# Performance work log

Hardware: AMD Instinct MI355X
Metric: run time of the kernel (lower is better)

Reference implementation:

```python
"""Hybrid diffusion / flow-matching backbone layer over latent tokens with a context prefix.

One trunk layer (DEPTH of them, stacked weights) = two adaLN-modulated residual sub-layers:
  1) parallel token-mixer branches with sigmoid-gated merge (Griffin-style):
     - branch A: multi-head latent attention (DeepSeek-V3 style low-rank q / kv, decoupled
       rotary key with 2-D axial rotary over the latent grid, QK-norm); latent queries attend
       in one softmax to all latent keys + all context keys, context queries attend to context keys.
     - branch B: FNet Fourier mixing: Re(FFT2 over (positions, group channels)) per channel group,
       context and latent as separate sequences, then a linear map.
     One combined input projection feeds both branches and their gates; one output projection.
  2) expert-choice routed SwiGLU mixture of experts (16 experts, capacity factor 2), each
     sample's latent tokens (and each sample's context tokens) routed as their own set.
Inputs:  x (BATCH, SEQ, D_MODEL), c (BATCH, D_MODEL), ctx (BATCH, CTX_LEN, D_MODEL), c_ctx (D_MODEL,)
Output:  latent stream (BATCH, SEQ, D_MODEL)
"""
import jax, jax.numpy as jnp
from jax import lax

D_MODEL = 1024
BATCH = 32
SEQ = 2048
DEPTH = 1

GRID_W = 64
CTX_LEN = 256
MLA_HEADS = 8
QK_NOPE = 64
QK_ROPE = 32
QK_DIM = QK_NOPE + QK_ROPE
V_DIM = 64
Q_LORA = 384
KV_LORA = 256
ROPE_THETA = 10000.0
Q_BLOCK = 128
F_GROUPS = 4
F_GROUP_DIM = 128
D_F = F_GROUPS * F_GROUP_DIM
OFF_Q = 0
OFF_KV = OFF_Q + Q_LORA
OFF_KPE = OFF_KV + KV_LORA
OFF_F = OFF_KPE + QK_ROPE
OFF_GA = OFF_F + D_F
OFF_GB = OFF_GA + D_MODEL
N_IN = OFF_GB + D_MODEL
N_EXPERTS = 16
D_EXPERT = 512
CAPACITY_FACTOR = 2
EPS = 1e-6


def _rms(x, g):
    xf = x.astype(jnp.float32)
    y = xf * lax.rsqrt(jnp.mean(xf * xf, axis=-1, keepdims=True) + EPS)
    return (y * g.astype(jnp.float32)).astype(x.dtype)


def _modulate(h, shift, scale):
    return h * (1.0 + scale) + shift


def _axial_tables(pos_row, pos_col, dtype):
    half = QK_ROPE // 2
    n_freq = half // 2
    inv_freq = 1.0 / (ROPE_THETA ** (jnp.arange(n_freq, dtype=jnp.float32) / n_freq))

    def tab(pos):
        ang = pos.astype(jnp.float32)[:, None] * inv_freq[None, :]
        ang = jnp.concatenate([ang, ang], axis=-1)[None, :, None, :]
        return jnp.cos(ang).astype(dtype), jnp.sin(ang).astype(dtype)

    cr, sr = tab(pos_row)
    cc, scol = tab(pos_col)
    return cr, sr, cc, scol


def _rope_axis(x, cos, sin):
    x1, x2 = jnp.split(x, 2, axis=-1)
    return x * cos + jnp.concatenate([-x2, x1], axis=-1) * sin


def _rope_2d(x, tabs):
    cr, sr, cc, scol = tabs
    xr, xc = jnp.split(x, 2, axis=-1)
    return jnp.concatenate([_rope_axis(xr, cr, sr), _rope_axis(xc, cc, scol)], axis=-1)


def _mla_qkv(p, q_a_g, kv_a_g, w_q_up, w_kv_up, q_g, k_g, tabs):
    """p: combined projection (B, T, N_IN). Returns q, k (B,T,H,QK_DIM), v (B,T,H,V_DIM)."""
    B, T, _ = p.shape
    cq = _rms(p[..., OFF_Q:OFF_KV], q_a_g)
    ckv = _rms(p[..., OFF_KV:OFF_KPE], kv_a_g)
    k_pe = p[..., OFF_KPE:OFF_F]
    q = (cq @ w_q_up).reshape(B, T, MLA_HEADS, QK_DIM)
    kv = (ckv @ w_kv_up).reshape(B, T, MLA_HEADS, QK_NOPE + V_DIM)
    k_nope, v = kv[..., :QK_NOPE], kv[..., QK_NOPE:]
    k = jnp.concatenate([k_nope, jnp.broadcast_to(k_pe[:, :, None, :], (B, T, MLA_HEADS, QK_ROPE))], axis=-1)
    q = _rms(q, q_g)
    k = _rms(k, k_g)
    if tabs is not None:
        q = jnp.concatenate([q[..., :QK_NOPE], _rope_2d(q[..., QK_NOPE:], tabs)], axis=-1)
        k = jnp.concatenate([k[..., :QK_NOPE], _rope_2d(k[..., QK_NOPE:], tabs)], axis=-1)
    return q, k, v


def _attend_dense(q, k, v):
    s = jnp.einsum('bqhd,bkhd->bhqk', q, k, preferred_element_type=jnp.float32) * (QK_DIM ** -0.5)
    pr = jax.nn.softmax(s, axis=-1).astype(v.dtype)
    return jnp.einsum('bhqk,bkhd->bqhd', pr, v)


def _attend_latent(q, k_lat, v_lat, k_ctx, v_ctx):
    """Latent queries: one softmax over all latent keys + all context keys, swept in query blocks."""
    B, T, H, _ = q.shape
    k_all = jnp.concatenate([k_lat, k_ctx], axis=1)
    v_all = jnp.concatenate([v_lat, v_ctx], axis=1)
    nb = T // Q_BLOCK
    qb = jnp.moveaxis(q.reshape(B, nb, Q_BLOCK, H, QK_DIM), 1, 0)
    o = lax.map(lambda qi: _attend_dense(qi, k_all, v_all), qb)
    return jnp.moveaxis(o, 0, 1).reshape(B, T, H * V_DIM)


def _fourier(f):
    """Re(FFT2) over (positions, channels) of each channel group; f (B, T, D_F)."""
    B, T, _ = f.shape
    fg = f.reshape(B, T, F_GROUPS, F_GROUP_DIM).astype(jnp.float32)
    y = jnp.fft.fft2(fg, axes=(1, 3), norm="ortho").real
    return y.reshape(B, T, D_F).astype(f.dtype)


def _expert_choice(h, w_r, w_g, w_u, w_d):
    """Each expert picks its top-C tokens of each sample's set; h (B, T, D)."""
    B, T, D = h.shape
    cap = (CAPACITY_FACTOR * T) // N_EXPERTS
    logits = jnp.einsum('btd,de->bte', h, w_r, preferred_element_type=jnp.float32)
    aff = jax.nn.softmax(logits, axis=-1)
    gate, idx = lax.top_k(jnp.swapaxes(aff, 1, 2), cap)
    xe = jax.vmap(lambda hb, ib: hb[ib])(h, idx)
    a = jnp.einsum('becd,edf->becf', xe, w_g)
    u = jnp.einsum('becd,edf->becf', xe, w_u)
    ye = jnp.einsum('becf,efd->becd', jax.nn.silu(a) * u, w_d) * gate[..., None].astype(h.dtype)
    return jax.vmap(lambda yb, ib: jnp.zeros((T, D), yb.dtype).at[ib.reshape(-1)].add(yb.reshape(-1, D)))(ye, idx)


def _merge(p, attn_o, four_o, w_o_attn, w_fourier, w_out):
    ga = jax.nn.sigmoid(p[..., OFF_GA:OFF_GB])
    gb = jax.nn.sigmoid(p[..., OFF_GB:N_IN])
    return (ga * (attn_o @ w_o_attn) + gb * (four_o @ w_fourier)) @ w_out


def setup_inputs(seed: int = 0) -> dict:
    key = jax.random.key(seed)
    ks = jax.random.split(key, 24)
    L, D = DEPTH, D_MODEL

    def nrm(k, shape, fan_in, mult=1.0):
        return jax.random.normal(k, shape, jnp.float32) * (mult * fan_in ** -0.5)

    def gain(k, shape):
        return 1.0 + 0.02 * jax.random.normal(k, shape, jnp.float32)

    return {
        "x": jax.random.normal(ks[0], (BATCH, SEQ, D), jnp.float32),
        "c": jax.random.normal(ks[1], (BATCH, D), jnp.float32),
        "ctx": jax.random.normal(ks[2], (BATCH, CTX_LEN, D), jnp.float32),
        "c_ctx": 0.5 * jax.random.normal(ks[3], (D,), jnp.float32),
        "w_mod": nrm(ks[4], (L, D, 6 * D), D, 0.5),
        "b_mod": 0.02 * jax.random.normal(ks[5], (L, 6 * D), jnp.float32),
        "norm1_g": gain(ks[6], (L, D)),
        "w_in": nrm(ks[7], (L, D, N_IN), D),
        "q_a_norm_g": gain(ks[8], (L, Q_LORA)),
        "kv_a_norm_g": gain(ks[9], (L, KV_LORA)),
        "w_q_up": nrm(ks[10], (L, Q_LORA, MLA_HEADS * QK_DIM), Q_LORA),
        "w_kv_up": nrm(ks[11], (L, KV_LORA, MLA_HEADS * (QK_NOPE + V_DIM)), KV_LORA),
        "q_norm_g": gain(ks[12], (L, QK_DIM)),
        "k_norm_g": gain(ks[13], (L, QK_DIM)),
        "w_o_attn": nrm(ks[14], (L, MLA_HEADS * V_DIM, D), MLA_HEADS * V_DIM),
        "w_fourier": nrm(ks[15], (L, D_F, D), D_F),
        "w_out": nrm(ks[16], (L, D, D), D),
        "norm2_g": gain(ks[17], (L, D)),
        "w_router": nrm(ks[18], (L, D, N_EXPERTS), D),
        "w_e_gate": nrm(ks[19], (L, N_EXPERTS, D, D_EXPERT), D),
        "w_e_up": nrm(ks[20], (L, N_EXPERTS, D, D_EXPERT), D),
        "w_e_down": nrm(ks[21], (L, N_EXPERTS, D_EXPERT, D), D_EXPERT),
    }


def reference(x, c, ctx, c_ctx, w_mod, b_mod, norm1_g, w_in, q_a_norm_g, kv_a_norm_g,
              w_q_up, w_kv_up, q_norm_g, k_norm_g, w_o_attn, w_fourier, w_out, norm2_g,
              w_router, w_e_gate, w_e_up, w_e_down):
    T = x.shape[1]
    rows = T // GRID_W
    pos_row = jnp.repeat(jnp.arange(rows, dtype=jnp.int32), GRID_W)
    pos_col = jnp.tile(jnp.arange(GRID_W, dtype=jnp.int32), rows)
    tabs = _axial_tables(pos_row, pos_col, x.dtype)
    s_lat = jax.nn.silu(c)
    s_ctx = jax.nn.silu(c_ctx)

    for l in range(DEPTH):
        last = l == DEPTH - 1
        mod_l = (s_lat @ w_mod[l] + b_mod[l])[:, None, :]
        mod_c = s_ctx @ w_mod[l] + b_mod[l]
        sh1, sc1, g1, sh2, sc2, g2 = jnp.split(mod_l, 6, axis=-1)
        csh1, csc1, cg1, csh2, csc2, cg2 = jnp.split(mod_c, 6, axis=-1)

        h = _modulate(_rms(x, norm1_g[l]), sh1, sc1)
        hc = _modulate(_rms(ctx, norm1_g[l]), csh1, csc1)
        p = h @ w_in[l]
        pc = hc @ w_in[l]
        mla_w = (q_a_norm_g[l], kv_a_norm_g[l], w_q_up[l], w_kv_up[l], q_norm_g[l], k_norm_g[l])
        q, k, v = _mla_qkv(p, *mla_w, tabs)
        qc, kc, vc = _mla_qkv(pc, *mla_w, None)
        attn_lat = _attend_latent(q, k, v, kc, vc)
        four_lat = _fourier(p[..., OFF_F:OFF_GA])
        x = x + g1 * _merge(p, attn_lat, four_lat, w_o_attn[l], w_fourier[l], w_out[l])

        if not last:
            B = ctx.shape[0]
            attn_ctx = _attend_dense(qc, kc, vc).reshape(B, CTX_LEN, MLA_HEADS * V_DIM)
            four_ctx = _fourier(pc[..., OFF_F:OFF_GA])
            ctx = ctx + cg1 * _merge(pc, attn_ctx, four_ctx, w_o_attn[l], w_fourier[l], w_out[l])

        moe_w = (w_router[l], w_e_gate[l], w_e_up[l], w_e_down[l])
        h2 = _modulate(_rms(x, norm2_g[l]), sh2, sc2)
        x = x + g2 * _expert_choice(h2, *moe_w)
        if not last:
            hc2 = _modulate(_rms(ctx, norm2_g[l]), csh2, csc2)
            ctx = ctx + cg2 * _expert_choice(hc2, *moe_w)
    return x
```

## Files before the change

kernel.hip:

```cpp
#include <hip/hip_runtime.h>
#include <hip/hip_cooperative_groups.h>
#include <cstdio>
#include <cstring>
#include <cstdint>
namespace cg = cooperative_groups;

#define DI __device__ __forceinline__
typedef unsigned short bf16_t;
typedef short bf16x8 __attribute__((ext_vector_type(8)));
typedef float f32x16 __attribute__((ext_vector_type(16)));
#define MFMA(a, b, c) __builtin_amdgcn_mfma_f32_32x32x16_bf16((a), (b), (c), 0, 0, 0)

constexpr int NB = 32, SEQ = 2048, DM = 1024, NT = NB * SEQ, CTXL = 256, NC = NB * CTXL;
constexpr int NH = 8, QKD = 96, VD = 64, QL = 384, KVL = 256, NKEY = SEQ + CTXL;
constexpr int N_IN = 3232, NINP = 3328;
constexpr int NE = 16, DE = 512, CAP = 256;
constexpr float EPS = 1e-6f;
constexpr int LDQKV = 672, LDCKV = 288;
constexpr int SMEM_BYTES = 73728;

struct TJob {
  const float* src; bf16_t* dst; const float* scale;
  int K, ldS, n_off, n_cnt, dst_row0, mode, batch, tiles_n, tile_start, pad0;
  long src_bstride, dst_bstride;
// ... 3 lines not shown
struct Params {
  const float *x, *c, *ctx, *c_ctx, *w_mod, *b_mod, *norm1_g, *q_norm_g, *k_norm_g, *norm2_g, *w_router;
  float* out;
  bf16_t *WinT, *WqT, *WkvT, *WoT, *WfT, *WoutT, *WguT, *WdT, *chanT, *posM;
  float *ropeTab, *mod;
  bf16_t *h, *pqkv, *pckv, *pf, *pg, *Q, *K, *Vt, *attn_o, *ABt, *four_o, *m, *h2, *hmid;
  float *aff, *gate;
  int* idx;
  int* inv;
  bf16_t* Y;
  TJob jobs[NJOBS];
  int n_ttiles, pad1;
};

typedef float f32x2v __attribute__((ext_vector_type(2)));
typedef __bf16 bf16x2v __attribute__((ext_vector_type(2)));
DI unsigned pk_bf16(float lo, float hi) { f32x2v v = {lo, hi}; bf16x2v b = __builtin_convertvector(v, bf16x2v); return __builtin_bit_cast(unsigned, b); }
DI int tid_() { int t = threadIdx.x; asm volatile("" : "+v"(t)); return t; }
DI float bf_lo(unsigned u) { return __uint_as_float(u << 16); }
DI float bf_hi(unsigned u) { return __uint_as_float(u & 0xffff0000u); }
DI float bf2f(bf16_t b) { return __uint_as_float(((unsigned)b) << 16); }
DI bf16_t f2bf(float f) { return (bf16_t)(pk_bf16(f, 0.f) & 0xffffu); }
DI float sigmoidf_(float x) { return 1.f / (1.f + __expf(-x)); }
DI int crow(int i, int hh) { return (i & 3) + 8 * (i >> 2) + 4 * hh; }
DI float wave_sum(float v) {
#pragma unroll
  for (int o = 32; o >= 1; o >>= 1) v += __shfl_xor(v, o);
  return v;
}
DI f32x16 zero16() { f32x16 z;
#pragma unroll
  for (int i = 0; i < 16; ++i) z[i] = 0.f; return z; }

template <int TM, int TN, int WM, int WN, bool SUMSQ, class AF, class BF>
DI void gemm_core(f32x16 (&acc)[TM][TN], AF arow, BF brow, int K, char* smem, float& sumsq) {
  constexpr int RA = 32 * TM * WM, RB = 32 * TN * WN, NA = RA / 32, NBR = RB / 32;
  constexpr int LDR = 128;
  constexpr int STAGE = (RA + RB) * LDR;
  static_assert(2 * STAGE <= SMEM_BYTES, "smem");
  static_assert(NBR == 4 && (NA == 3 || NA == 4), "loader shape");
  const int t = tid_(), lane = t & 63, w = t >> 6, r = lane & 31, hh = lane >> 5;
  const int wm = w % WM, wn = w / WM;
  const int row0 = t >> 3;
  const int c = (t & 7) ^ ((row0 >> 1) & 7);
  const bf16_t* pa0 = arow(row0) + c * 8; const bf16_t* pa1 = arow(row0 + 32) + c * 8; const bf16_t* pa2 = arow(row0 + 64) + c * 8;
  const bf16_t* pa3 = (NA > 3) ? arow(row0 + 96) + c * 8 : pa2;
  const bf16_t* pb0 = brow(row0) + c * 8; const bf16_t* pb1 = brow(row0 + 32) + c * 8; const bf16_t* pb2 = brow(row0 + 64) + c * 8; const bf16_t* pb3 = brow(row0 + 96) + c * 8;
#define GLDS(gp, lp) __builtin_amdgcn_global_load_lds((const unsigned*)(gp), (__attribute__((address_space(3))) unsigned*)(lp), 16, 0, 0)
#define G_ISSUE(base, ko) do { char* l_ = (base) + t * 16; \
    GLDS(pa0 + (ko), l_); GLDS(pa1 + (ko), l_ + 4096); GLDS(pa2 + (ko), l_ + 8192); if (NA > 3) GLDS(pa3 + (ko), l_ + 12288); \
    char* m_ = l_ + RA * LDR; \
    GLDS(pb0 + (ko), m_); GLDS(pb1 + (ko), m_ + 4096); GLDS(pb2 + (ko), m_ + 8192); GLDS(pb3 + (ko), m_ + 12288); } while (0)
  G_ISSUE(smem, 0);
  __syncthreads();
  const int nk = K >> 6;
  const int sw = (r >> 1) & 7;
  const int aoff = (wm * TM * 32 + r) * LDR, boff = RA * LDR + (wn * TN * 32 + r) * LDR;
  auto compute = [&](const char* cur) {
    const char* As = cur + aoff;
    const char* Bs = cur + boff;
    bf16x8 a0[TM], b0[TN], a1[TM], b1[TN];
#define LOADF(A_, B_, ks) do { const int po_ = (((ks) * 2 + hh) ^ sw) * 16; \
      _Pragma("unroll") for (int tm = 0; tm < TM; ++tm) A_[tm] = *(const bf16x8*)(As + tm * 32 * LDR + po_); \
      _Pragma("unroll") for (int tn = 0; tn < TN; ++tn) B_[tn] = *(const bf16x8*)(Bs + tn * 32 * LDR + po_); } while (0)
#define MMF(A_, B_) do { if (SUMSQ) { uint4 u = __builtin_bit_cast(uint4, B_[0]); \
        float e0 = bf_lo(u.x), e1 = bf_hi(u.x), e2 = bf_lo(u.y), e3 = bf_hi(u.y), e4 = bf_lo(u.z), e5 = bf_hi(u.z), e6 = bf_lo(u.w), e7 = bf_hi(u.w); \
        sumsq += e0 * e0 + e1 * e1 + e2 * e2 + e3 * e3 + e4 * e4 + e5 * e5 + e6 * e6 + e7 * e7; } \
      _Pragma("unroll") for (int tm = 0; tm < TM; ++tm) _Pragma("unroll") for (int tn = 0; tn < TN; ++tn) acc[tm][tn] = MFMA(A_[tm], B_[tn], acc[tm][tn]); } while (0)
    LOADF(a0, b0, 0);
    LOADF(a1, b1, 1);
    MMF(a0, b0);
    LOADF(a0, b0, 2);
    MMF(a1, b1);
    LOADF(a1, b1, 3);
    MMF(a0, b0);
    MMF(a1, b1);
    constexpr int NF = TM + TN, NM = TM * TN;
    __builtin_amdgcn_sched_group_barrier(0x100, NF, 0);
    __builtin_amdgcn_sched_group_barrier(0x100, NF, 0);
    __builtin_amdgcn_sched_group_barrier(0x008, NM, 0);
    __builtin_amdgcn_sched_group_barrier(0x100, NF, 0);
    __builtin_amdgcn_sched_group_barrier(0x008, NM, 0);
    __builtin_amdgcn_sched_group_barrier(0x100, NF, 0);
    __builtin_amdgcn_sched_group_barrier(0x008, NM, 0);
    __builtin_amdgcn_sched_group_barrier(0x008, NM, 0);
  };
  for (int kt = 0; kt < nk - 1; ++kt) {
    G_ISSUE(smem + ((kt + 1) & 1) * STAGE, (kt + 1) * 64);
    __builtin_amdgcn_sched_barrier(0);
    compute(smem + (kt & 1) * STAGE);
    __builtin_amdgcn_sched_barrier(0);
    __syncthreads();
  }
  compute(smem + ((nk - 1) & 1) * STAGE);
  __syncthreads();
}

constexpr int LDT = 272;
template <class F>
DI void stage_tile(const f32x16 (&acc)[2][2], char* tile, F f) {
  const int t = tid_(), lane = t & 63, w = t >> 6, r = lane & 31, hh = lane >> 5;
  const int wm = w & 1, wn = w >> 1;
#pragma unroll
  for (int tm = 0; tm < 2; ++tm)
#pragma unroll
    for (int tn = 0; tn < 2; ++tn) {
      char* d = tile + (wn * 64 + tn * 32 + r) * LDT + (wm * 64 + tm * 32 + 4 * hh) * 2;
#pragma unroll
      for (int q = 0; q < 4; ++q) {
        uint2 o; o.x = pk_bf16(f(acc[tm][tn][4 * q]), f(acc[tm][tn][4 * q + 1])); o.y = pk_bf16(f(acc[tm][tn][4 * q + 2]), f(acc[tm][tn][4 * q + 3]));
        *(uint2*)(d + 16 * q) = o;
      }
    }
}
template <class RF>
DI void copy_tile(const char* tile, RF dst, int nch) {
  const int t = tid_(), ch = t & 15, r0 = t >> 4;
  if (ch < nch) {
#pragma unroll
    for (int i = 0; i < 8; ++i) {
      const int row = r0 + 16 * i;
      const uint4 v = *(const uint4*)(tile + row * LDT + ch * 16);
      *(uint4*)(dst(row) + ch * 8) = v;
    }
  }
}

DI void transpose_tile(const TJob& j, int tile, char* smem) {
// ... 110 lines not shown
          v[q] = (k > 1024) ? 0.f : (part ? ctab[(k * tt - 512) & 2047] : ctab[(k * tt) & 2047]);
        }
        uint4 o; o.x = pk_bf16(v[0], v[1]); o.y = pk_bf16(v[2], v[3]); o.z = pk_bf16(v[4], v[5]); o.w = pk_bf16(v[6], v[7]);
        *(uint4*)(p.posM + (size_t)R * 2048 + c8) = o;
      }
      continue;
    }
    u -= nPos;
    if (u == 0) {
      for (int e = t; e < 256 * 128; e += 256) {
        const int m2 = e >> 7, cc = e & 127, mm = m2 & 127;
        float v = (m2 < 128) ? ctab[(mm * cc * 16) & 2047] : ctab[(mm * cc * 16 - 512) & 2047];
        p.chanT[e] = f2bf(v);
      }
    } else if (u == 1) {
      for (int e = t; e < 64 * 8; e += 256) {
        const int pos = e >> 3, jf = e & 7;
        const float inv = 1.0f / powf(10000.0f, (float)jf / 8.0f);
        const float ang = (float)pos * inv;
        p.ropeTab[e * 2 + 0] = cosf(ang);
        p.ropeTab[e * 2 + 1] = sinf(ang);
      }
    } else {
      uint4 z; z.x = z.y = z.z = z.w = 0u;
      uint4* dp = (uint4*)(p.WinT + (size_t)N_IN * DM);
      for (int e = t; e < (NINP - N_IN) * DM / 8; e += 256) dp[e] = z;
    }
  }
}

DI void phase1(const Params& p) {
  const int t_ = tid_(); const int lane = t_ & 63, w = t_ >> 6;
  const int gw = blockIdx.x * 4 + w, nw = gridDim.x * 4;
  for (int R = gw; R < NT + NC; R += nw) {
    const float* src; const float* md;
    if (R < NT) { src = p.x + (size_t)R * DM; md = p.mod + (R >> 11) * 6144; }
    else { src = p.ctx + (size_t)(R - NT) * DM; md = p.mod + 32 * 6144; }
    float4 v[4]; float ss = 0.f;
#pragma unroll
    for (int i = 0; i < 4; ++i) { v[i] = *(const float4*)(src + lane * 4 + 256 * i); ss += v[i].x * v[i].x + v[i].y * v[i].y + v[i].z * v[i].z + v[i].w * v[i].w; }
    ss = wave_sum(ss);
    const float rr = rsqrtf(ss * (1.f / DM) + EPS);
#pragma unroll
    for (int i = 0; i < 4; ++i) {
      const int d = lane * 4 + 256 * i;
      const float4 g = *(const float4*)(p.norm1_g + d);
      const float4 sh = *(const float4*)(md + d);
      const float4 sc = *(const float4*)(md + 1024 + d);
      const float o0 = v[i].x * rr * g.x * (1.f + sc.x) + sh.x;
      const float o1 = v[i].y * rr * g.y * (1.f + sc.y) + sh.y;
      const float o2 = v[i].z * rr * g.z * (1.f + sc.z) + sh.z;
      const float o3 = v[i].w * rr * g.w * (1.f + sc.w) + sh.w;
      uint2 o; o.x = pk_bf16(o0, o1); o.y = pk_bf16(o2, o3);
      *(uint2*)(p.h + (size_t)R * DM + d) = o;
    }
  }
}

DI void phase2(const Params& p, char* smem) {
  const int t = tid_(), lane = t & 63, w = t >> 6, r = lane & 31, hh = lane >> 5;
  const int wm = w & 1, wn = w >> 1;
  const int xcd = blockIdx.x & 7, jl = blockIdx.x >> 3, nl = gridDim.x >> 3;
  for (int L = jl; L < 1664 + 24; L += nl) {
    int tokTile, ft; const bool lat = L < 1664;
    if (lat) { const int tg = L / 208, rem = L % 208; ft = rem >> 3; tokTile = xcd * 64 + tg * 8 + (rem & 7); }
    else { const int u = L - 1664; tokTile = 512 + xcd * 8 + u / 3; const int q = u % 3; ft = (q == 2) ? 25 : 3 + q; }
    f32x16 acc[2][2];
#pragma unroll
    for (int a = 0; a < 2; ++a)
#pragma unroll
      for (int b = 0; b < 2; ++b) acc[a][b] = zero16();
    const bf16_t* Ab = p.WinT + (size_t)ft * 128 * DM;
    const bf16_t* Bb = p.h + (size_t)tokTile * 128 * DM;
    float dummy = 0.f;
    gemm_core<2, 2, 2, 2, false>(acc, [&](int row) { return Ab + (size_t)row * DM; }, [&](int row) { return Bb + (size_t)row * DM; }, DM, smem, dummy);
    {
      bf16_t* base; int ld, nch = 16; bool sg = false;
      const int tok0 = tokTile * 128;
      if (lat) {
        if (ft < 5) { base = p.pqkv + (size_t)tok0 * LDQKV + ft * 128; ld = LDQKV; }
        else if (ft < 9) { base = p.pf + (size_t)tok0 * 512 + (ft - 5) * 128; ld = 512; }
        else if (ft < 25) { base = p.pg + (size_t)tok0 * 2048 + (ft - 9) * 128; ld = 2048; sg = true; }
        else { base = p.pqkv + (size_t)tok0 * LDQKV + 640; ld = LDQKV; nch = 4; }
      } else {
        const int ct0 = tok0 - NT;
        if (ft < 5) { base = p.pckv + (size_t)ct0 * LDCKV + (ft - 3) * 128; ld = LDCKV; }
        else { base = p.pckv + (size_t)ct0 * LDCKV + 256; ld = LDCKV; nch = 4; }
      }
      if (sg) stage_tile(acc, smem, [](float v) { return sigmoidf_(v); });
      else stage_tile(acc, smem, [](float v) { return v; });
      __syncthreads();
      copy_tile(smem, [&](int row) { return base + (size_t)row * ld; }, nch);
      __syncthreads();
    }
  }
}

DI void rope_pair(float& x1, float& x2, const float* tab) { const float c = tab[0], s = tab[1]; const float a = x1 * c - x2 * s, b = x2 * c + x1 * s; x1 = a; x2 = b; }

DI void phase3(const Params& p, char* smem) {
  const int t = tid_(), lane = t & 63, w = t >> 6, r = lane & 31, hh = lane >> 5;
  const int nKV = 576, nQ = 512, nCh = 512;
  const int xcd = blockIdx.x & 7, jl = blockIdx.x >> 3, nl = gridDim.x >> 3;
  for (int it = jl; it < nKV + nQ + nCh; it += nl) {
    if (it < nKV) {
      const int tl_ = it >> 3, hd = it & 7;
      const bool lat = tl_ < 64;
      const int tokTile = lat ? xcd * 64 + tl_ : 512 + xcd * 8 + (tl_ - 64);
      const bf16_t* Bb; int ldb; const bf16_t* kpeb;
      int b, key0;
      if (lat) { Bb = p.pqkv + (size_t)tokTile * 128 * LDQKV + QL; ldb = LDQKV; kpeb = p.pqkv + (size_t)tokTile * 128 * LDQKV + 640; b = tokTile >> 4; key0 = (tokTile & 15) * 128; }
      else { const int ct = tokTile - 512; Bb = p.pckv + (size_t)ct * 128 * LDCKV; ldb = LDCKV; kpeb = Bb + 256; b = ct >> 1; key0 = SEQ + (ct & 1) * 128; }
      const bf16_t* Ab = p.WkvT + (size_t)hd * 128 * KVL;
      f32x16 acc[4][1];
#pragma unroll
      for (int a = 0; a < 4; ++a) acc[a][0] = zero16();
      float sumsq = 0.f;
      gemm_core<4, 1, 1, 4, true>(acc, [&](int row) { return Ab + (size_t)row * KVL; }, [&](int row) { return Bb + (size_t)row * ldb; }, KVL, smem, sumsq);
      sumsq += __shfl_xor(sumsq, 32);
      const float ra = rsqrtf(sumsq * (1.f / KVL) + EPS);
      const int tl = w * 32 + r;
      const int key = key0 + tl;
      float kp[16];
#pragma unroll
      for (int q = 0; q < 4; ++q) {
        const uint2 u = *(const uint2*)(kpeb + (size_t)tl * ldb + 8 * q + 4 * hh);
        kp[4 * q + 0] = bf_lo(u.x); kp[4 * q + 1] = bf_hi(u.x); kp[4 * q + 2] = bf_lo(u.y); kp[4 * q + 3] = bf_hi(u.y);
      }
      float ss = 0.f;
#pragma unroll
      for (int tm = 0; tm < 4; ++tm)
#pragma unroll
        for (int i = 0; i < 16; ++i) { const float v = acc[tm][0][i] * ra; acc[tm][0][i] = v; if (tm < 2) ss += v * v; }
#pragma unroll
      for (int i = 0; i < 16; ++i) ss += kp[i] * kp[i];
      ss += __shfl_xor(ss, 32);
      const float rk = rsqrtf(ss * (1.f / QKD) + EPS);
#pragma unroll
      for (int i = 0; i < 16; ++i) kp[i] *= rk * p.k_norm_g[64 + crow(i, hh)];
      if (lat) {
        const int pos = key;
        const float* tr = p.ropeTab + ((pos >> 6) * 8 + 4 * hh) * 2;
        const float* tc = p.ropeTab + ((pos & 63) * 8 + 4 * hh) * 2;
#pragma unroll
        for (int i = 0; i < 4; ++i) { rope_pair(kp[i], kp[i + 4], tr + 2 * i); rope_pair(kp[8 + i], kp[12 + i], tc + 2 * i); }
      }
      bf16_t* Kd = p.K + ((size_t)(b * NH + hd) * NKEY + key) * QKD;
#pragma unroll
      for (int tm = 0; tm < 2; ++tm)
#pragma unroll
        for (int q = 0; q < 4; ++q) {
          const int f = tm * 32 + 8 * q + 4 * hh;
          const float4 g = *(const float4*)(p.k_norm_g + f);
          uint2 o; o.x = pk_bf16(acc[tm][0][4 * q] * rk * g.x, acc[tm][0][4 * q + 1] * rk * g.y); o.y = pk_bf16(acc[tm][0][4 * q + 2] * rk * g.z, acc[tm][0][4 * q + 3] * rk * g.w);
          *(uint2*)(Kd + f) = o;
        }
#pragma unroll
      for (int q = 0; q < 4; ++q) {
        uint2 o; o.x = pk_bf16(kp[4 * q], kp[4 * q + 1]); o.y = pk_bf16(kp[4 * q + 2], kp[4 * q + 3]);
        *(uint2*)(Kd + 64 + 8 * q + 4 * hh) = o;
      }
      bf16_t* Vd = p.Vt + (size_t)(b * NH + hd) * VD * NKEY + key;
#pragma unroll
      for (int tm = 2; tm < 4; ++tm)
#pragma unroll
        for (int i = 0; i < 16; ++i) Vd[(size_t)((tm - 2) * 32 + crow(i, hh)) * NKEY] = f2bf(acc[tm][0][i]);
    } else if (it < nKV + nQ) {
      const int u = it - nKV;
      const int tokTile = xcd * 64 + (u >> 3), hd = u & 7;
      const bf16_t* Bb = p.pqkv + (size_t)tokTile * 128 * LDQKV;
      const bf16_t* Ab = p.WqT + (size_t)hd * QKD * QL;
      f32x16 acc[3][1];
#pragma unroll
      for (int a = 0; a < 3; ++a) acc[a][0] = zero16();
      float sumsq = 0.f;
      gemm_core<3, 1, 1, 4, true>(acc, [&](int row) { return Ab + (size_t)row * QL; }, [&](int row) { return Bb + (size_t)row * LDQKV; }, QL, smem, sumsq);
      sumsq += __shfl_xor(sumsq, 32);
      const float ra = rsqrtf(sumsq * (1.f / QL) + EPS);
      const int tl = w * 32 + r;
      const int b = tokTile >> 4, pos = (tokTile & 15) * 128 + tl;
      float ss = 0.f;
#pragma unroll
      for (int tm = 0; tm < 3; ++tm)
#pragma unroll
        for (int i = 0; i < 16; ++i) { const float v = acc[tm][0][i] * ra; acc[tm][0][i] = v; ss += v * v; }
      ss += __shfl_xor(ss, 32);
      const float rh = rsqrtf(ss * (1.f / QKD) + EPS);
#pragma unroll
      for (int tm = 0; tm < 3; ++tm)
#pragma unroll
        for (int q = 0; q < 4; ++q) {
          const float4 g = *(const float4*)(p.q_norm_g + tm * 32 + 8 * q + 4 * hh);
          acc[tm][0][4 * q] *= rh * g.x; acc[tm][0][4 * q + 1] *= rh * g.y; acc[tm][0][4 * q + 2] *= rh * g.z; acc[tm][0][4 * q + 3] *= rh * g.w;
        }
      {
        const float* tr = p.ropeTab + ((pos >> 6) * 8 + 4 * hh) * 2;
        const float* tc = p.ropeTab + ((pos & 63) * 8 + 4 * hh) * 2;
#pragma unroll
        for (int i = 0; i < 4; ++i) {
          float a0 = acc[2][0][i], a1 = acc[2][0][i + 4], c0 = acc[2][0][8 + i], c1 = acc[2][0][12 + i];
          rope_pair(a0, a1, tr + 2 * i); rope_pair(c0, c1, tc + 2 * i);
          acc[2][0][i] = a0; acc[2][0][i + 4] = a1; acc[2][0][8 + i] = c0; acc[2][0][12 + i] = c1;
        }
      }
      const float qs = 0.10206207261596575f * 1.4426950408889634f;
      bf16_t* Qd = p.Q + ((size_t)(b * NH + hd) * SEQ + pos) * QKD;
#pragma unroll
      for (int tm = 0; tm < 3; ++tm)
#pragma unroll
        for (int q = 0; q < 4; ++q) {
          uint2 o; o.x = pk_bf16(acc[tm][0][4 * q] * qs, acc[tm][0][4 * q + 1] * qs); o.y = pk_bf16(acc[tm][0][4 * q + 2] * qs, acc[tm][0][4 * q + 3] * qs);
          *(uint2*)(Qd + tm * 32 + 8 * q + 4 * hh) = o;
        }
    } else {
      const int u = it - nKV - nQ;
      const int ft = u & 1, tt = (u >> 1) & 15, g = (u >> 5) & 3, b = xcd * 4 + (u >> 7);
      const int wm = w & 1, wn = w >> 1;
      const bf16_t* Ab = p.chanT + (size_t)ft * 128 * 128;
      const bf16_t* Bb = p.pf + (size_t)(b * SEQ + tt * 128) * 512 + g * 128;
      f32x16 acc[2][2];
#pragma unroll
      for (int a = 0; a < 2; ++a)
#pragma unroll
        for (int c = 0; c < 2; ++c) acc[a][c] = zero16();
      float dummy = 0.f;
      gemm_core<2, 2, 2, 2, false>(acc, [&](int row) { return Ab + (size_t)row * 128; }, [&](int row) { return Bb + (size_t)row * 512; }, 128, smem, dummy);
#pragma unroll
      for (int tm = 0; tm < 2; ++tm)
#pragma unroll
        for (int tn = 0; tn < 2; ++tn) {
          const int tpos = tt * 128 + wn * 64 + tn * 32 + r;
#pragma unroll
          for (int i = 0; i < 16; ++i) {
            const int mm = wm * 64 + tm * 32 + crow(i, hh);
            p.ABt[((size_t)(b * 512 + g * 128 + mm)) * 4096 + ft * 2048 + tpos] = f2bf(acc[tm][tn][i]);
          }
        }
    }
  }
}

DI void attn_item(const Params& p, int it, char* smem) {
  const int t = tid_(), lane = t & 63, w = t >> 6, r = lane & 31, hh = lane >> 5;
  const int qt = it & 15, bh = it >> 4;
  constexpr int KROW = 208, VROW = 136, KBYTES = 64 * KROW, STAGE = KBYTES + 64 * VROW;
  const bf16_t* Kb = p.K + (size_t)bh * NKEY * QKD;
  const bf16_t* Vb = p.Vt + (size_t)bh * VD * NKEY;
  const int qpos = qt * 128 + w * 32 + r;
  const bf16_t* Qp = p.Q + ((size_t)bh * SEQ + qpos) * QKD + hh * 8;
  bf16x8 qf[6];
#pragma unroll
  for (int c = 0; c < 6; ++c) qf[c] = *(const bf16x8*)(Qp + c * 16);
  f32x16 o[2]; o[0] = zero16(); o[1] = zero16();
  float mrun = -INFINITY, lrun = 0.f;
  const int kid0 = t, kid1 = t + 256, kid2 = t + 512;
  const int kgo0 = (kid0 / 12) * QKD + (kid0 % 12) * 8, kgo1 = (kid1 / 12) * QKD + (kid1 % 12) * 8, kgo2 = (kid2 / 12) * QKD + (kid2 % 12) * 8;
  const int klo0 = (kid0 / 12) * KROW + (kid0 % 12) * 16, klo1 = (kid1 / 12) * KROW + (kid1 % 12) * 16, klo2 = (kid2 / 12) * KROW + (kid2 % 12) * 16;
  const int vid0 = t, vid1 = t + 256;
  const int vgo0 = (vid0 >> 3) * NKEY + (vid0 & 7) * 8, vgo1 = (vid1 >> 3) * NKEY + (vid1 & 7) * 8;
  const int vlo0 = KBYTES + (vid0 >> 3) * VROW + (vid0 & 7) * 16, vlo1 = KBYTES + (vid1 >> 3) * VROW + (vid1 & 7) * 16;
  uint4 rk0, rk1, rk2, rv0, rv1;
  rk0 = *(const uint4*)(Kb + kgo0); rk1 = *(const uint4*)(Kb + kgo1); rk2 = *(const uint4*)(Kb + kgo2);
  rv0 = *(const uint4*)(Vb + vgo0); rv1 = *(const uint4*)(Vb + vgo1);
  __builtin_amdgcn_sched_barrier(0);
#define ATT_STORE(base) do { \
    *(uint4*)((base) + klo0) = rk0; *(uint4*)((base) + klo1) = rk1; *(uint4*)((base) + klo2) = rk2; \
    { uint2* d = (uint2*)((base) + vlo0); d[0] = make_uint2(rv0.x, rv0.y); d[1] = make_uint2(rv0.z, rv0.w); } \
    { uint2* d = (uint2*)((base) + vlo1); d[0] = make_uint2(rv1.x, rv1.y); d[1] = make_uint2(rv1.z, rv1.w); } } while (0)
  ATT_STORE(smem);
  __syncthreads();
// ... 39 lines not shown
        uint4 pu;
        pu.x = pk_bf16(s[t2][8 * s2 + 0], s[t2][8 * s2 + 1]); pu.y = pk_bf16(s[t2][8 * s2 + 2], s[t2][8 * s2 + 3]);
        pu.z = pk_bf16(s[t2][8 * s2 + 4], s[t2][8 * s2 + 5]); pu.w = pk_bf16(s[t2][8 * s2 + 6], s[t2][8 * s2 + 7]);
        const bf16x8 pb = __builtin_bit_cast(bf16x8, pu);
#pragma unroll
        for (int vt = 0; vt < 2; ++vt) {
          const char* vp = cur + KBYTES + (vt * 32 + r) * VROW + (t2 * 32 + 16 * s2 + 4 * hh) * 2;
          const uint2 lo = *(const uint2*)(vp), hi = *(const uint2*)(vp + 16);
          uint4 vu; vu.x = lo.x; vu.y = lo.y; vu.z = hi.x; vu.w = hi.y;
          o[vt] = MFMA(__builtin_bit_cast(bf16x8, vu), pb, o[vt]);
        }
      }
    __builtin_amdgcn_sched_barrier(0);
    if (more) { char* nxt = smem + ((kt + 1) & 1) * STAGE; ATT_STORE(nxt); }
    __syncthreads();
  }
  lrun += __shfl_xor(lrun, 32);
  const float inv = 1.f / lrun;
  const int b = bh >> 3, hd = bh & 7;
  bf16_t* od = p.attn_o + (size_t)(b * SEQ + qpos) * 512 + hd * 64;
#pragma unroll
  for (int vt = 0; vt < 2; ++vt)
#pragma unroll
    for (int q = 0; q < 4; ++q) {
      uint2 ou; ou.x = pk_bf16(o[vt][4 * q] * inv, o[vt][4 * q + 1] * inv); ou.y = pk_bf16(o[vt][4 * q + 2] * inv, o[vt][4 * q + 3] * inv);
      *(uint2*)(od + vt * 32 + 8 * q + 4 * hh) = ou;
    }
}

DI void phase4(const Params& p, char* smem) {
  const int t = tid_(), lane = t & 63, w = t >> 6, r = lane & 31, hh = lane >> 5;
  const int nDft = 144, nAtt = 512;
  const int xcd = blockIdx.x & 7, jl = blockIdx.x >> 3, nl = gridDim.x >> 3;
  for (int it = jl; it < nDft + nAtt; it += nl) {
    if (it < nDft) {
      const int bl = it / 36, rem = it % 36, ct = rem / 9, kt = rem % 9, b = xcd * 4 + bl;
      const int wm = w & 1, wn = w >> 1;
      const bf16_t* Ab = p.ABt + (size_t)(b * 512 + ct * 128) * 4096;
      const bf16_t* Cb = p.posM + (size_t)kt * 128 * 2048;
      const bf16_t* Sb = p.posM + (size_t)(1152 + kt * 128) * 2048;
      f32x16 acc1[2][2], acc2[2][2];
#pragma unroll
      for (int a = 0; a < 2; ++a)
#pragma unroll
        for (int c = 0; c < 2; ++c) { acc1[a][c] = zero16(); acc2[a][c] = zero16(); }
      float dummy = 0.f;
      gemm_core<2, 2, 2, 2, false>(acc1, [&](int row) { return Ab + (size_t)row * 4096; }, [&](int row) { return Cb + (size_t)row * 2048; }, 2048, smem, dummy);
      gemm_core<2, 2, 2, 2, false>(acc2, [&](int row) { return Ab + (size_t)row * 4096 + 2048; }, [&](int row) { return Sb + (size_t)row * 2048; }, 2048, smem, dummy);
      const float sc = 1.f / 512.f;
#pragma unroll
      for (int tm = 0; tm < 2; ++tm)
#pragma unroll
        for (int tn = 0; tn < 2; ++tn) {
          const int kpos = kt * 128 + wn * 64 + tn * 32 + r;
          const int moff = ct * 128 + wm * 64 + tm * 32 + 4 * hh;
          if (kpos <= 1024) {
            bf16_t* d = p.four_o + (size_t)(b * SEQ + kpos) * 512 + moff;
#pragma unroll
            for (int q = 0; q < 4; ++q) {
              uint2 ou; ou.x = pk_bf16((acc1[tm][tn][4 * q] - acc2[tm][tn][4 * q]) * sc, (acc1[tm][tn][4 * q + 1] - acc2[tm][tn][4 * q + 1]) * sc);
              ou.y = pk_bf16((acc1[tm][tn][4 * q + 2] - acc2[tm][tn][4 * q + 2]) * sc, (acc1[tm][tn][4 * q + 3] - acc2[tm][tn][4 * q + 3]) * sc);
              *(uint2*)(d + 8 * q) = ou;
            }
          }
          if (kpos >= 1 && kpos <= 1023) {
            bf16_t* d = p.four_o + (size_t)(b * SEQ + 2048 - kpos) * 512 + moff;
#pragma unroll
            for (int q = 0; q < 4; ++q) {
              uint2 ou; ou.x = pk_bf16((acc1[tm][tn][4 * q] + acc2[tm][tn][4 * q]) * sc, (acc1[tm][tn][4 * q + 1] + acc2[tm][tn][4 * q + 1]) * sc);
              ou.y = pk_bf16((acc1[tm][tn][4 * q + 2] + acc2[tm][tn][4 * q + 2]) * sc, (acc1[tm][tn][4 * q + 3] + acc2[tm][tn][4 * q + 3]) * sc);
              *(uint2*)(d + 8 * q) = ou;
            }
          }
        }
    } else {
      attn_item(p, xcd * 512 + (it - nDft), smem);
    }
  }
}

DI void phase5(const Params& p, char* smem) {
// ... 410 lines not shown
```

Before: 3.945 ms.

## Prefetch next tile across GEMM calls, interleave loads, stage epilogue stores

```diff
diff --git a/kernel.hip b/kernel.hip
--- a/kernel.hip
+++ b/kernel.hip
@@ -59,12 +59,20 @@
 #pragma unroll
   for (int i = 0; i < 16; ++i) z[i] = 0.f; return z; }
 
-template <int TM, int TN, int WM, int WN, bool SUMSQ, class AF, class BF>
-DI void gemm_core(f32x16 (&acc)[TM][TN], AF arow, BF brow, int K, char* smem, float& sumsq) {
+DI void wait_vm0() { asm volatile("s_waitcnt vmcnt(0)" ::: "memory"); }
+DI void wait_lgkm0() { asm volatile("s_waitcnt lgkmcnt(0)" ::: "memory"); }
+DI void bar_() { __builtin_amdgcn_s_barrier(); }
+DI void lds_sync() { wait_lgkm0(); bar_(); }
+#define GLDS(gp, lp) __builtin_amdgcn_global_load_lds((const unsigned*)(gp), (__attribute__((address_space(3))) unsigned*)(lp), 16, 0, 0)
+#define SB_ __builtin_amdgcn_sched_barrier(0)
+constexpr int EPI_OFF = 32768;
+
+template <int TM, int TN, int WM, int WN, bool SUMSQ, class AF, class BF, class AFN, class BFN>
+DI void gemm_core2(f32x16 (&acc)[TM][TN], AF arow, BF brow, int K, char* smem, float& sumsq, bool pre, bool hasNext, AFN arowN, BFN browN) {
   constexpr int RA = 32 * TM * WM, RB = 32 * TN * WN, NA = RA / 32, NBR = RB / 32;
   constexpr int LDR = 128;
-  constexpr int STAGE = (RA + RB) * LDR;
-  static_assert(2 * STAGE <= SMEM_BYTES, "smem");
+  constexpr int STAGE = 32768;
+  static_assert((RA + RB) * LDR <= STAGE, "stage");
   static_assert(NBR == 4 && (NA == 3 || NA == 4), "loader shape");
   const int t = tid_(), lane = t & 63, w = t >> 6, r = lane & 31, hh = lane >> 5;
   const int wm = w % WM, wn = w / WM;
@@ -73,19 +81,20 @@
   const bf16_t* pa0 = arow(row0) + c * 8; const bf16_t* pa1 = arow(row0 + 32) + c * 8; const bf16_t* pa2 = arow(row0 + 64) + c * 8;
   const bf16_t* pa3 = (NA > 3) ? arow(row0 + 96) + c * 8 : pa2;
   const bf16_t* pb0 = brow(row0) + c * 8; const bf16_t* pb1 = brow(row0 + 32) + c * 8; const bf16_t* pb2 = brow(row0 + 64) + c * 8; const bf16_t* pb3 = brow(row0 + 96) + c * 8;
-#define GLDS(gp, lp) __builtin_amdgcn_global_load_lds((const unsigned*)(gp), (__attribute__((address_space(3))) unsigned*)(lp), 16, 0, 0)
-#define G_ISSUE(base, ko) do { char* l_ = (base) + t * 16; \
-    GLDS(pa0 + (ko), l_); GLDS(pa1 + (ko), l_ + 4096); GLDS(pa2 + (ko), l_ + 8192); if (NA > 3) GLDS(pa3 + (ko), l_ + 12288); \
-    char* m_ = l_ + RA * LDR; \
-    GLDS(pb0 + (ko), m_); GLDS(pb1 + (ko), m_ + 4096); GLDS(pb2 + (ko), m_ + 8192); GLDS(pb3 + (ko), m_ + 12288); } while (0)
-  G_ISSUE(smem, 0);
-  __syncthreads();
+  if (!pre) {
+    char* l_ = smem + t * 16; char* m_ = l_ + RA * LDR;
+    GLDS(pa0, l_); GLDS(pa1, l_ + 4096); GLDS(pa2, l_ + 8192); if (NA > 3) GLDS(pa3, l_ + 12288);
+    GLDS(pb0, m_); GLDS(pb1, m_ + 4096); GLDS(pb2, m_ + 8192); GLDS(pb3, m_ + 12288);
+  }
+  wait_vm0(); bar_();
   const int nk = K >> 6;
   const int sw = (r >> 1) & 7;
   const int aoff = (wm * TM * 32 + r) * LDR, boff = RA * LDR + (wn * TN * 32 + r) * LDR;
-  auto compute = [&](const char* cur) {
+  auto compute = [&](const char* cur, char* nxt, bool issue, const bf16_t* q0, const bf16_t* q1, const bf16_t* q2, const bf16_t* q3,
+                     const bf16_t* s0, const bf16_t* s1, const bf16_t* s2, const bf16_t* s3) {
     const char* As = cur + aoff;
     const char* Bs = cur + boff;
+    char* l_ = nxt + t * 16; char* m_ = l_ + RA * LDR;
     bf16x8 a0[TM], b0[TN], a1[TM], b1[TN];
 #define LOADF(A_, B_, ks) do { const int po_ = (((ks) * 2 + hh) ^ sw) * 16; \
       _Pragma("unroll") for (int tm = 0; tm < TM; ++tm) A_[tm] = *(const bf16x8*)(As + tm * 32 * LDR + po_); \
@@ -96,31 +105,49 @@
       _Pragma("unroll") for (int tm = 0; tm < TM; ++tm) _Pragma("unroll") for (int tn = 0; tn < TN; ++tn) acc[tm][tn] = MFMA(A_[tm], B_[tn], acc[tm][tn]); } while (0)
     LOADF(a0, b0, 0);
     LOADF(a1, b1, 1);
+    SB_;
+    if (issue) { GLDS(q0, l_); GLDS(q1, l_ + 4096); }
+    SB_;
+    __builtin_amdgcn_s_setprio(1);
     MMF(a0, b0);
     LOADF(a0, b0, 2);
+    SB_;
+    if (issue) { GLDS(q2, l_ + 8192); if (NA > 3) GLDS(q3, l_ + 12288); }
+    SB_;
     MMF(a1, b1);
     LOADF(a1, b1, 3);
+    SB_;
+    if (issue) { GLDS(s0, m_); GLDS(s1, m_ + 4096); }
+    SB_;
     MMF(a0, b0);
+    SB_;
+    if (issue) { GLDS(s2, m_ + 8192); GLDS(s3, m_ + 12288); }
+    SB_;
     MMF(a1, b1);
-    constexpr int NF = TM + TN, NM = TM * TN;
-    __builtin_amdgcn_sched_group_barrier(0x100, NF, 0);
-    __builtin_amdgcn_sched_group_barrier(0x100, NF, 0);
-    __builtin_amdgcn_sched_group_barrier(0x008, NM, 0);
-    __builtin_amdgcn_sched_group_barrier(0x100, NF, 0);
-    __builtin_amdgcn_sched_group_barrier(0x008, NM, 0);
-    __builtin_amdgcn_sched_group_barrier(0x100, NF, 0);
-    __builtin_amdgcn_sched_group_barrier(0x008, NM, 0);
-    __builtin_amdgcn_sched_group_barrier(0x008, NM, 0);
+    __builtin_amdgcn_s_setprio(0);
   };
   for (int kt = 0; kt < nk - 1; ++kt) {
-    G_ISSUE(smem + ((kt + 1) & 1) * STAGE, (kt + 1) * 64);
-    __builtin_amdgcn_sched_barrier(0);
-    compute(smem + (kt & 1) * STAGE);
-    __builtin_amdgcn_sched_barrier(0);
-    __syncthreads();
-  }
-  compute(smem + ((nk - 1) & 1) * STAGE);
-  __syncthreads();
+    const int ko = (kt + 1) * 64;
+    SB_;
+    compute(smem + (kt & 1) * STAGE, smem + ((kt + 1) & 1) * STAGE, true, pa0 + ko, pa1 + ko, pa2 + ko, pa3 + ko, pb0 + ko, pb1 + ko, pb2 + ko, pb3 + ko);
+    SB_;
+    wait_vm0(); bar_();
+  }
+  {
+    const bf16_t *q0 = pa0, *q1 = pa0, *q2 = pa0, *q3 = pa0, *s0 = pa0, *s1 = pa0, *s2 = pa0, *s3 = pa0;
+    if (hasNext) {
+      q0 = arowN(row0) + c * 8; q1 = arowN(row0 + 32) + c * 8; q2 = arowN(row0 + 64) + c * 8; q3 = (NA > 3) ? arowN(row0 + 96) + c * 8 : q2;
+      s0 = browN(row0) + c * 8; s1 = browN(row0 + 32) + c * 8; s2 = browN(row0 + 64) + c * 8; s3 = browN(row0 + 96) + c * 8;
+    }
+    SB_;
+    compute(smem + ((nk - 1) & 1) * STAGE, smem, hasNext, q0, q1, q2, q3, s0, s1, s2, s3);
+    SB_;
+    lds_sync();
+  }
+}
+template <int TM, int TN, int WM, int WN, bool SUMSQ, class AF, class BF>
+DI void gemm_core(f32x16 (&acc)[TM][TN], AF arow, BF brow, int K, char* smem, float& sumsq) {
+  gemm_core2<TM, TN, WM, WN, SUMSQ>(acc, arow, brow, K, smem, sumsq, false, false, arow, brow);
 }
 
 constexpr int LDT = 272;
@@ -297,39 +324,52 @@
 DI void phase1(const Params& p) {
   const int t_ = tid_(); const int lane = t_ & 63, w = t_ >> 6;
   const int gw = blockIdx.x * 4 + w, nw = gridDim.x * 4;
-  for (int R = gw; R < NT + NC; R += nw) {
-    const float* src; const float* md;
-    if (R < NT) { src = p.x + (size_t)R * DM; md = p.mod + (R >> 11) * 6144; }
-    else { src = p.ctx + (size_t)(R - NT) * DM; md = p.mod + 32 * 6144; }
-    float4 v[4]; float ss = 0.f;
-#pragma unroll
-    for (int i = 0; i < 4; ++i) { v[i] = *(const float4*)(src + lane * 4 + 256 * i); ss += v[i].x * v[i].x + v[i].y * v[i].y + v[i].z * v[i].z + v[i].w * v[i].w; }
-    ss = wave_sum(ss);
-    const float rr = rsqrtf(ss * (1.f / DM) + EPS);
+  for (int R0 = gw; R0 < NT + NC; R0 += 2 * nw) {
+    const int R1 = R0 + nw; const bool has1 = R1 < NT + NC;
+    const float* src0 = (R0 < NT) ? p.x + (size_t)R0 * DM : p.ctx + (size_t)(R0 - NT) * DM;
+    const float* src1 = has1 ? ((R1 < NT) ? p.x + (size_t)R1 * DM : p.ctx + (size_t)(R1 - NT) * DM) : src0;
+    const float* md0 = p.mod + ((R0 < NT) ? (R0 >> 11) : 32) * 6144;
+    const float* md1 = p.mod + ((has1 && R1 < NT) ? (R1 >> 11) : 32) * 6144;
+    float4 v0[4], v1[4]; float s0 = 0.f, s1 = 0.f;
+#pragma unroll
+    for (int i = 0; i < 4; ++i) { v0[i] = *(const float4*)(src0 + lane * 4 + 256 * i); v1[i] = *(const float4*)(src1 + lane * 4 + 256 * i); }
+#pragma unroll
+    for (int i = 0; i < 4; ++i) { s0 += v0[i].x * v0[i].x + v0[i].y * v0[i].y + v0[i].z * v0[i].z + v0[i].w * v0[i].w; s1 += v1[i].x * v1[i].x + v1[i].y * v1[i].y + v1[i].z * v1[i].z + v1[i].w * v1[i].w; }
+    s0 = wave_sum(s0); s1 = wave_sum(s1);
+    const float r0 = rsqrtf(s0 * (1.f / DM) + EPS), r1 = rsqrtf(s1 * (1.f / DM) + EPS);
 #pragma unroll
     for (int i = 0; i < 4; ++i) {
       const int d = lane * 4 + 256 * i;
       const float4 g = *(const float4*)(p.norm1_g + d);
-      const float4 sh = *(const float4*)(md + d);
-      const float4 sc = *(const float4*)(md + 1024 + d);
-      const float o0 = v[i].x * rr * g.x * (1.f + sc.x) + sh.x;
-      const float o1 = v[i].y * rr * g.y * (1.f + sc.y) + sh.y;
-      const float o2 = v[i].z * rr * g.z * (1.f + sc.z) + sh.z;
-      const float o3 = v[i].w * rr * g.w * (1.f + sc.w) + sh.w;
-      uint2 o; o.x = pk_bf16(o0, o1); o.y = pk_bf16(o2, o3);
-      *(uint2*)(p.h + (size_t)R * DM + d) = o;
+      {
+        const float4 sh = *(const float4*)(md0 + d), sc = *(const float4*)(md0 + 1024 + d);
+        uint2 o; o.x = pk_bf16(v0[i].x * r0 * g.x * (1.f + sc.x) + sh.x, v0[i].y * r0 * g.y * (1.f + sc.y) + sh.y);
+        o.y = pk_bf16(v0[i].z * r0 * g.z * (1.f + sc.z) + sh.z, v0[i].w * r0 * g.w * (1.f + sc.w) + sh.w);
+        *(uint2*)(p.h + (size_t)R0 * DM + d) = o;
+      }
+      if (has1) {
+        const float4 sh = *(const float4*)(md1 + d), sc = *(const float4*)(md1 + 1024 + d);
+        uint2 o; o.x = pk_bf16(v1[i].x * r1 * g.x * (1.f + sc.x) + sh.x, v1[i].y * r1 * g.y * (1.f + sc.y) + sh.y);
+        o.y = pk_bf16(v1[i].z * r1 * g.z * (1.f + sc.z) + sh.z, v1[i].w * r1 * g.w * (1.f + sc.w) + sh.w);
+        *(uint2*)(p.h + (size_t)R1 * DM + d) = o;
+      }
     }
   }
 }
 
 DI void phase2(const Params& p, char* smem) {
-  const int t = tid_(), lane = t & 63, w = t >> 6, r = lane & 31, hh = lane >> 5;
-  const int wm = w & 1, wn = w >> 1;
   const int xcd = blockIdx.x & 7, jl = blockIdx.x >> 3, nl = gridDim.x >> 3;
+  auto decode = [&](int L, int& tokTile, int& ft) {
+    if (L < 1664) { const int tg = L / 208, rem = L % 208; ft = rem >> 3; tokTile = xcd * 64 + tg * 8 + (rem & 7); }
+    else { const int u = L - 1664; tokTile = 512 + xcd * 8 + u / 3; const int q = u % 3; ft = (q == 2) ? 25 : 3 + q; }
+  };
+  bool pre = false;
   for (int L = jl; L < 1664 + 24; L += nl) {
-    int tokTile, ft; const bool lat = L < 1664;
-    if (lat) { const int tg = L / 208, rem = L % 208; ft = rem >> 3; tokTile = xcd * 64 + tg * 8 + (rem & 7); }
-    else { const int u = L - 1664; tokTile = 512 + xcd * 8 + u / 3; const int q = u % 3; ft = (q == 2) ? 25 : 3 + q; }
+    int tokTile, ft, tokTileN = 0, ftN = 0;
+    decode(L, tokTile, ft);
+    const bool lat = L < 1664;
+    const int Ln = L + nl; const bool hasNext = Ln < 1664 + 24;
+    if (hasNext) decode(Ln, tokTileN, ftN);
     f32x16 acc[2][2];
 #pragma unroll
     for (int a = 0; a < 2; ++a)
@@ -337,8 +377,12 @@
       for (int b = 0; b < 2; ++b) acc[a][b] = zero16();
     const bf16_t* Ab = p.WinT + (size_t)ft * 128 * DM;
     const bf16_t* Bb = p.h + (size_t)tokTile * 128 * DM;
+    const bf16_t* AbN = p.WinT + (size_t)ftN * 128 * DM;
+    const bf16_t* BbN = p.h + (size_t)tokTileN * 128 * DM;
     float dummy = 0.f;
-    gemm_core<2, 2, 2, 2, false>(acc, [&](int row) { return Ab + (size_t)row * DM; }, [&](int row) { return Bb + (size_t)row * DM; }, DM, smem, dummy);
+    gemm_core2<2, 2, 2, 2, false>(acc, [&](int row) { return Ab + (size_t)row * DM; }, [&](int row) { return Bb + (size_t)row * DM; }, DM, smem, dummy,
+                                  pre, hasNext, [&](int row) { return AbN + (size_t)row * DM; }, [&](int row) { return BbN + (size_t)row * DM; });
+    pre = hasNext;
     {
       bf16_t* base; int ld, nch = 16; bool sg = false;
       const int tok0 = tokTile * 128;
@@ -352,11 +396,11 @@
         if (ft < 5) { base = p.pckv + (size_t)ct0 * LDCKV + (ft - 3) * 128; ld = LDCKV; }
         else { base = p.pckv + (size_t)ct0 * LDCKV + 256; ld = LDCKV; nch = 4; }
       }
-      if (sg) stage_tile(acc, smem, [](float v) { return sigmoidf_(v); });
-      else stage_tile(acc, smem, [](float v) { return v; });
-      __syncthreads();
-      copy_tile(smem, [&](int row) { return base + (size_t)row * ld; }, nch);
-      __syncthreads();
+      char* tile = smem + EPI_OFF;
+      if (sg) stage_tile(acc, tile, [](float v) { return sigmoidf_(v); });
+      else stage_tile(acc, tile, [](float v) { return v; });
+      lds_sync();
+      copy_tile(tile, [&](int row) { return base + (size_t)row * ld; }, nch);
     }
   }
 }
@@ -410,26 +454,42 @@
 #pragma unroll
         for (int i = 0; i < 4; ++i) { rope_pair(kp[i], kp[i + 4], tr + 2 * i); rope_pair(kp[8 + i], kp[12 + i], tc + 2 * i); }
       }
-      bf16_t* Kd = p.K + ((size_t)(b * NH + hd) * NKEY + key) * QKD;
-#pragma unroll
-      for (int tm = 0; tm < 2; ++tm)
+      {
+        char* kt_ = smem; char* vt_ = smem + 128 * 208;
+        char* kd = kt_ + tl * 208;
+#pragma unroll
+        for (int tm = 0; tm < 2; ++tm)
+#pragma unroll
+          for (int q = 0; q < 4; ++q) {
+            const int f = tm * 32 + 8 * q + 4 * hh;
+            const float4 g = *(const float4*)(p.k_norm_g + f);
+            uint2 o; o.x = pk_bf16(acc[tm][0][4 * q] * rk * g.x, acc[tm][0][4 * q + 1] * rk * g.y); o.y = pk_bf16(acc[tm][0][4 * q + 2] * rk * g.z, acc[tm][0][4 * q + 3] * rk * g.w);
+            *(uint2*)(kd + f * 2) = o;
+          }
 #pragma unroll
         for (int q = 0; q < 4; ++q) {
-          const int f = tm * 32 + 8 * q + 4 * hh;
-          const float4 g = *(const float4*)(p.k_norm_g + f);
-          uint2 o; o.x = pk_bf16(acc[tm][0][4 * q] * rk * g.x, acc[tm][0][4 * q + 1] * rk * g.y); o.y = pk_bf16(acc[tm][0][4 * q + 2] * rk * g.z, acc[tm][0][4 * q + 3] * rk * g.w);
-          *(uint2*)(Kd + f) = o;
+          uint2 o; o.x = pk_bf16(kp[4 * q], kp[4 * q + 1]); o.y = pk_bf16(kp[4 * q + 2], kp[4 * q + 3]);
+          *(uint2*)(kd + (64 + 8 * q + 4 * hh) * 2) = o;
         }
 #pragma unroll
-      for (int q = 0; q < 4; ++q) {
-        uint2 o; o.x = pk_bf16(kp[4 * q], kp[4 * q + 1]); o.y = pk_bf16(kp[4 * q + 2], kp[4 * q + 3]);
-        *(uint2*)(Kd + 64 + 8 * q + 4 * hh) = o;
-      }
-      bf16_t* Vd = p.Vt + (size_t)(b * NH + hd) * VD * NKEY + key;
-#pragma unroll
-      for (int tm = 2; tm < 4; ++tm)
-#pragma unroll
-        for (int i = 0; i < 16; ++i) Vd[(size_t)((tm - 2) * 32 + crow(i, hh)) * NKEY] = f2bf(acc[tm][0][i]);
+        for (int tm = 2; tm < 4; ++tm)
+#pragma unroll
+          for (int i = 0; i < 16; ++i) *(bf16_t*)(vt_ + ((tm - 2) * 32 + crow(i, hh)) * 272 + tl * 2) = f2bf(acc[tm][0][i]);
+        __syncthreads();
+        bf16_t* Kg = p.K + ((size_t)(b * NH + hd) * NKEY + key0) * QKD;
+#pragma unroll
+        for (int i = 0; i < 6; ++i) {
+          const int id = t + 256 * i, row = id / 12, ch = id % 12;
+          *(uint4*)(Kg + row * QKD + ch * 8) = *(const uint4*)(kt_ + row * 208 + ch * 16);
+        }
+        bf16_t* Vg = p.Vt + (size_t)(b * NH + hd) * VD * NKEY + key0;
+#pragma unroll
+        for (int i = 0; i < 4; ++i) {
+          const int row = (t >> 4) + 16 * i, ch = t & 15;
+          *(uint4*)(Vg + (size_t)row * NKEY + ch * 8) = *(const uint4*)(vt_ + row * 272 + ch * 16);
+        }
+        __syncthreads();
+      }
     } else if (it < nKV + nQ) {
       const int u = it - nKV;
       const int tokTile = xcd * 64 + (u >> 3), hd = u & 7;
@@ -469,14 +529,24 @@
         }
       }
       const float qs = 0.10206207261596575f * 1.4426950408889634f;
-      bf16_t* Qd = p.Q + ((size_t)(b * NH + hd) * SEQ + pos) * QKD;
-#pragma unroll
-      for (int tm = 0; tm < 3; ++tm)
-#pragma unroll
-        for (int q = 0; q < 4; ++q) {
-          uint2 o; o.x = pk_bf16(acc[tm][0][4 * q] * qs, acc[tm][0][4 * q + 1] * qs); o.y = pk_bf16(acc[tm][0][4 * q + 2] * qs, acc[tm][0][4 * q + 3] * qs);
-          *(uint2*)(Qd + tm * 32 + 8 * q + 4 * hh) = o;
+      {
+        char* qd = smem + tl * 208;
+#pragma unroll
+        for (int tm = 0; tm < 3; ++tm)
+#pragma unroll
+          for (int q = 0; q < 4; ++q) {
+            uint2 o; o.x = pk_bf16(acc[tm][0][4 * q] * qs, acc[tm][0][4 * q + 1] * qs); o.y = pk_bf16(acc[tm][0][4 * q + 2] * qs, acc[tm][0][4 * q + 3] * qs);
+            *(uint2*)(qd + (tm * 32 + 8 * q + 4 * hh) * 2) = o;
+          }
+        __syncthreads();
+        bf16_t* Qg = p.Q + ((size_t)(b * NH + hd) * SEQ + (tokTile & 15) * 128) * QKD;
+#pragma unroll
+        for (int i = 0; i < 6; ++i) {
+          const int id = t + 256 * i, row = id / 12, ch = id % 12;
+          *(uint4*)(Qg + row * QKD + ch * 8) = *(const uint4*)(smem + row * 208 + ch * 16);
         }
+        __syncthreads();
+      }
     } else {
       const int u = it - nKV - nQ;
       const int ft = u & 1, tt = (u >> 1) & 15, g = (u >> 5) & 3, b = xcd * 4 + (u >> 7);
@@ -489,18 +559,12 @@
 #pragma unroll
         for (int c = 0; c < 2; ++c) acc[a][c] = zero16();
       float dummy = 0.f;
-      gemm_core<2, 2, 2, 2, false>(acc, [&](int row) { return Ab + (size_t)row * 128; }, [&](int row) { return Bb + (size_t)row * 512; }, 128, smem, dummy);
-#pragma unroll
-      for (int tm = 0; tm < 2; ++tm)
-#pragma unroll
-        for (int tn = 0; tn < 2; ++tn) {
-          const int tpos = tt * 128 + wn * 64 + tn * 32 + r;
-#pragma unroll
-          for (int i = 0; i < 16; ++i) {
-            const int mm = wm * 64 + tm * 32 + crow(i, hh);
-            p.ABt[((size_t)(b * 512 + g * 128 + mm)) * 4096 + ft * 2048 + tpos] = f2bf(acc[tm][tn][i]);
-          }
-        }
+      gemm_core<2, 2, 2, 2, false>(acc, [&](int row) { return Bb + (size_t)row * 512; }, [&](int row) { return Ab + (size_t)row * 128; }, 128, smem, dummy);
+      stage_tile(acc, smem, [](float v) { return v; });
+      __syncthreads();
+      bf16_t* dst0 = p.ABt + ((size_t)(b * 512 + g * 128)) * 4096 + ft * 2048 + tt * 128;
+      copy_tile(smem, [&](int row) { return dst0 + (size_t)row * 4096; }, 16);
+      __syncthreads();
     }
   }
 }
@@ -606,6 +670,7 @@
   const int t = tid_(), lane = t & 63, w = t >> 6, r = lane & 31, hh = lane >> 5;
   const int nDft = 144, nAtt = 512;
   const int xcd = blockIdx.x & 7, jl = blockIdx.x >> 3, nl = gridDim.x >> 3;
+  bool dftPre = false;
   for (int it = jl; it < nDft + nAtt; it += nl) {
     if (it < nDft) {
       const int bl = it / 36, rem = it % 36, ct = rem / 9, kt = rem % 9, b = xcd * 4 + bl;
@@ -619,8 +684,15 @@
 #pragma unroll
         for (int c = 0; c < 2; ++c) { acc1[a][c] = zero16(); acc2[a][c] = zero16(); }
       float dummy = 0.f;
-      gemm_core<2, 2, 2, 2, false>(acc1, [&](int row) { return Ab + (size_t)row * 4096; }, [&](int row) { return Cb + (size_t)row * 2048; }, 2048, smem, dummy);
-      gemm_core<2, 2, 2, 2, false>(acc2, [&](int row) { return Ab + (size_t)row * 4096 + 2048; }, [&](int row) { return Sb + (size_t)row * 2048; }, 2048, smem, dummy);
+      const int itn = it + nl; const bool hasNext = itn < nDft;
+      const int remn = itn % 36, ctn = remn / 9, ktn = remn % 9, bn = xcd * 4 + itn / 36;
+      const bf16_t* AbN = p.ABt + (size_t)(bn * 512 + ctn * 128) * 4096;
+      const bf16_t* CbN = p.posM + (size_t)ktn * 128 * 2048;
+      gemm_core2<2, 2, 2, 2, false>(acc1, [&](int row) { return Ab + (size_t)row * 4096; }, [&](int row) { return Cb + (size_t)row * 2048; }, 2048, smem, dummy,
+                                    dftPre, true, [&](int row) { return Ab + (size_t)row * 4096 + 2048; }, [&](int row) { return Sb + (size_t)row * 2048; });
+      gemm_core2<2, 2, 2, 2, false>(acc2, [&](int row) { return Ab + (size_t)row * 4096 + 2048; }, [&](int row) { return Sb + (size_t)row * 2048; }, 2048, smem, dummy,
+                                    true, hasNext, [&](int row) { return AbN + (size_t)row * 4096; }, [&](int row) { return CbN + (size_t)row * 2048; });
+      dftPre = hasNext;
       const float sc = 1.f / 512.f;
 #pragma unroll
       for (int tm = 0; tm < 2; ++tm)
```

Result: faster. 3.857 ms (-2.2%).
